# Kernel optimization log

Hardware: AMD Instinct MI355X
Metric: run time of the kernel (lower is better)

Reference implementation:

```python
"""Hybrid decoder trunk: DEPTH layers, each with sandwich-normalised macaron SwiGLU FFNs around a
parallel two-mixer token-mixing sub-layer (stick-breaking attention + differential attention with
rotary), merged by per-channel sigmoid gates (Griffin-style), followed by a gated per-layer input
embedding.

Inputs:
  x         (BATCH, SEQ, D_MODEL) float32   residual stream
  p         (DEPTH, BATCH, SEQ, 256) float32 per-layer input embeddings
  positions (BATCH, SEQ) int32              absolute token positions (rotary)
  stacked per-layer parameters with leading DEPTH axis
Output:
  (BATCH, SEQ, D_MODEL) residual stream after DEPTH layers
"""
import math
import jax, jax.numpy as jnp
from jax import lax
import numpy as np

D_MODEL = 1024
BATCH = 4
SEQ = 4096
DEPTH = 4

PLE_DIM = 256
D_FF = 2816
SB_HEADS = 8
SB_HEAD_DIM = 64
DF_HEADS = 4
DF_QK_DIM = 64
DF_V_DIM = 2 * DF_QK_DIM
SB_W = SB_HEADS * SB_HEAD_DIM
DF_QK_W = DF_HEADS * 2 * DF_QK_DIM
DF_W = DF_HEADS * DF_V_DIM
IN_SPLITS = (SB_W, SB_W, SB_W, DF_QK_W, DF_QK_W, DF_W, D_MODEL, D_MODEL)
D_IN = SB_W * 3 + DF_QK_W * 2 + DF_W + 2 * D_MODEL
BLOCK_Q = 128
ROPE_THETA = 10000.0
NORM_EPS = 1e-6
SUBLN_EPS = 1e-5


def rms_norm(x, g, eps=NORM_EPS):
    xf = x.astype(jnp.float32)
    y = xf * lax.rsqrt(jnp.mean(xf * xf, axis=-1, keepdims=True) + eps)
    return (y * g.astype(jnp.float32)).astype(x.dtype)


def swiglu(x, w_gu, w_down):
    g, u = jnp.split(x @ w_gu, 2, axis=-1)
    return (jax.nn.silu(g) * u) @ w_down


def rope(x, positions):
    half = x.shape[-1] // 2
    inv_freq = ROPE_THETA ** (-jnp.arange(half, dtype=jnp.float32) / half)
    ang = positions.astype(jnp.float32)[..., None] * inv_freq
    cos = jnp.cos(ang)[:, :, None, None, :]
    sin = jnp.sin(ang)[:, :, None, None, :]
    x1 = x[..., :half].astype(jnp.float32)
    x2 = x[..., half:].astype(jnp.float32)
    return jnp.concatenate([x1 * cos - x2 * sin, x2 * cos + x1 * sin], axis=-1).astype(x.dtype)


def to_query_blocks(q):
    b, h, s = q.shape[:3]
    qb = q.reshape((b, h, s // BLOCK_Q, BLOCK_Q) + q.shape[3:])
    return jnp.moveaxis(qb, 2, 0)


def from_query_blocks(o):
    nb, b, h, bq, d = o.shape
    return jnp.moveaxis(o, 0, 2).reshape(b, h, nb * bq, d)


def stick_breaking_attention(q, k, v):
    s_len, d = q.shape[2], q.shape[3]
    scale = 1.0 / math.sqrt(d)
    key_pos = jnp.arange(s_len)

    def one_block(args):
        qi, bi = args
        q_pos = bi * BLOCK_Q + jnp.arange(BLOCK_Q)
        strict = key_pos[None, :] < q_pos[:, None]
        z = jnp.einsum('bhqd,bhkd->bhqk', qi, k).astype(jnp.float32) * scale
        log_one_minus = jnp.where(strict, jax.nn.log_sigmoid(-z), 0.0)
        later = lax.cumsum(log_one_minus, axis=3, reverse=True) - log_one_minus
        w = jnp.where(strict, jnp.exp(jax.nn.log_sigmoid(z) + later), 0.0)
        return jnp.einsum('bhqk,bhkd->bhqd', w.astype(v.dtype), v)

    nb = s_len // BLOCK_Q
    out = lax.map(one_block, (to_query_blocks(q), jnp.arange(nb)))
    return from_query_blocks(out)


def differential_attention(q, k, v, lam):
    s_len, d = q.shape[2], q.shape[4]
    scale = 1.0 / math.sqrt(d)
    key_pos = jnp.arange(s_len)

    def one_block(args):
        qi, bi = args
        q_pos = bi * BLOCK_Q + jnp.arange(BLOCK_Q)
        causal = key_pos[None, :] <= q_pos[:, None]
        z = jnp.einsum('bhqcd,bhkcd->bhcqk', qi, k).astype(jnp.float32) * scale
        z = jnp.where(causal, z, -jnp.inf)
        probs = jax.nn.softmax(z, axis=-1)
        a = probs[:, :, 0] - lam * probs[:, :, 1]
        return jnp.einsum('bhqk,bhkd->bhqd', a.astype(v.dtype), v)

    nb = s_len // BLOCK_Q
    out = lax.map(one_block, (to_query_blocks(q), jnp.arange(nb)))
    return from_query_blocks(out)


def setup_inputs(seed: int = 0) -> dict:
    key = jax.random.key(seed)
    ks = jax.random.split(key, 24)
    f32 = jnp.float32

    def w(k, shape, fan_in):
        return jax.random.normal(k, shape, f32) * (fan_in ** -0.5)

    def gain(k, n):
        return 1.0 + 0.05 * jax.random.normal(k, (DEPTH, n), f32)

    offsets = jax.random.randint(ks[2], (BATCH, 1), 0, SEQ, dtype=jnp.int32)
    positions = (jnp.arange(SEQ, dtype=jnp.int32)[None, :] + offsets).astype(jnp.int32)
    return {
        "x": jax.random.normal(ks[0], (BATCH, SEQ, D_MODEL), f32),
        "p": jax.random.normal(ks[1], (DEPTH, BATCH, SEQ, PLE_DIM), f32),
        "positions": positions,
        "ffn1_pre_g": gain(ks[3], D_MODEL),
        "ffn1_w_gu": w(ks[4], (DEPTH, D_MODEL, 2 * D_FF), D_MODEL),
        "ffn1_w_down": w(ks[5], (DEPTH, D_FF, D_MODEL), D_FF),
        "ffn1_post_g": gain(ks[6], D_MODEL),
        "mix_pre_g": gain(ks[7], D_MODEL),
        "w_in": w(ks[8], (DEPTH, D_MODEL, D_IN), D_MODEL),
        "diff_lambda": 0.1 * jax.random.normal(ks[9], (DEPTH, 4, DF_QK_DIM), f32),
        "diff_subln_g": gain(ks[10], DF_V_DIM),
        "w_branch_sb": w(ks[11], (DEPTH, SB_W, D_MODEL), SB_W),
        "w_branch_diff": w(ks[12], (DEPTH, DF_W, D_MODEL), DF_W),
        "w_out": w(ks[13], (DEPTH, D_MODEL, D_MODEL), D_MODEL),
        "mix_post_g": gain(ks[14], D_MODEL),
        "ffn2_pre_g": gain(ks[15], D_MODEL),
        "ffn2_w_gu": w(ks[16], (DEPTH, D_MODEL, 2 * D_FF), D_MODEL),
        "ffn2_w_down": w(ks[17], (DEPTH, D_FF, D_MODEL), D_FF),
        "ffn2_post_g": gain(ks[18], D_MODEL),
        "ple_pre_g": gain(ks[19], D_MODEL),
        "w_ple_gate": w(ks[20], (DEPTH, D_MODEL, D_MODEL), D_MODEL),
        "w_ple_proj": w(ks[21], (DEPTH, PLE_DIM, D_MODEL), PLE_DIM),
        "ple_post_g": gain(ks[22], D_MODEL),
    }


def reference(x, p, positions,
              ffn1_pre_g, ffn1_w_gu, ffn1_w_down, ffn1_post_g,
              mix_pre_g, w_in, diff_lambda, diff_subln_g, w_branch_sb, w_branch_diff, w_out, mix_post_g,
              ffn2_pre_g, ffn2_w_gu, ffn2_w_down, ffn2_post_g,
              ple_pre_g, w_ple_gate, w_ple_proj, ple_post_g):
    b, s, _ = x.shape
    split_at = [int(o) for o in np.cumsum(IN_SPLITS)[:-1]]
    h = x
    for i in range(DEPTH):
        f = swiglu(rms_norm(h, ffn1_pre_g[i]), ffn1_w_gu[i], ffn1_w_down[i])
        h = h + 0.5 * rms_norm(f, ffn1_post_g[i])

        u = rms_norm(h, mix_pre_g[i])
        sb_q, sb_k, sb_v, df_q, df_k, df_v, g_sb, g_df = jnp.split(u @ w_in[i], split_at, axis=-1)

        heads_sb = lambda t: t.reshape(b, s, SB_HEADS, SB_HEAD_DIM).transpose(0, 2, 1, 3)
        o_sb = stick_breaking_attention(heads_sb(sb_q), heads_sb(sb_k), heads_sb(sb_v))
        y_sb = o_sb.transpose(0, 2, 1, 3).reshape(b, s, SB_W) @ w_branch_sb[i]

        lam_init = 0.8 - 0.6 * math.exp(-0.3 * i)
        lp = diff_lambda[i].astype(jnp.float32)
        lam = jnp.exp(jnp.sum(lp[0] * lp[1])) - jnp.exp(jnp.sum(lp[2] * lp[3])) + lam_init
        dq = rope(df_q.reshape(b, s, DF_HEADS, 2, DF_QK_DIM), positions).transpose(0, 2, 1, 3, 4)
        dk = rope(df_k.reshape(b, s, DF_HEADS, 2, DF_QK_DIM), positions).transpose(0, 2, 1, 3, 4)
        dv = df_v.reshape(b, s, DF_HEADS, DF_V_DIM).transpose(0, 2, 1, 3)
        o_df = differential_attention(dq, dk, dv, lam)
        o_df = rms_norm(o_df, diff_subln_g[i], SUBLN_EPS) * (1.0 - lam_init)
        y_df = o_df.transpose(0, 2, 1, 3).reshape(b, s, DF_W) @ w_branch_diff[i]

        merged = jax.nn.sigmoid(g_sb) * y_sb + jax.nn.sigmoid(g_df) * y_df
        h = h + rms_norm(merged @ w_out[i], mix_post_g[i])

        f = swiglu(rms_norm(h, ffn2_pre_g[i]), ffn2_w_gu[i], ffn2_w_down[i])
        h = h + 0.5 * rms_norm(f, ffn2_post_g[i])

        gate = jax.nn.sigmoid(rms_norm(h, ple_pre_g[i]) @ w_ple_gate[i])
        e = (p[i] @ w_ple_proj[i]) * gate
        h = h + rms_norm(e, ple_post_g[i])
    return h
```

## Files before the change

kernel.hip:

```cpp
#include <hip/hip_runtime.h>
#include <hip/hip_cooperative_groups.h>
#include <cstdio>
#include <cstdint>
#include <cmath>
namespace cg = cooperative_groups;
namespace pg8 {
#define PG8_LAS __attribute__((address_space(3)))
typedef unsigned short bf16_t;
typedef short bf16x8 __attribute__((ext_vector_type(8)));
typedef float f32x4 __attribute__((ext_vector_type(4)));
typedef unsigned u32x4 __attribute__((ext_vector_type(4)));
constexpr int BM = 256, BK = 64, HALF = 128, HTB = HALF * BK * 2  , STAGE_BYTES = 8 * HTB, NXCD = 8, WGM = 8;

__host__ __device__ __forceinline__ int lds_byte(int r, int c) { const int st = (r >> 4) * 2 + (c >> 5), rr = r & 15, cc = c & 31, ob = rr * 64 + cc * 2; return st * 1024 + (ob ^ (((ob >> 9) & 1) << 5)); }
__host__ __device__ __forceinline__ void stage_rc(int b, int& R, int& C) { const int st = b / 1024, sb = b % 1024, swz = sb ^ (((sb >> 9) & 1) << 5); R = (st >> 1) * 16 + swz / 64; C = (st & 1) * 32 + (swz % 64) / 2; }
__host__ __device__ __forceinline__ int perm32(int rho) { const int n = rho >> 4, i = rho & 15; return 8 * (i >> 2) + 4 * n + (i & 3); }

struct Unit { int pm, pn; };
struct Gemm { const bf16_t* A; const bf16_t* Bt; int M, N, K; };

struct StaticOrder {
    int nM, nN, nwg, G, c;
    __host__ __device__ void init(int M, int N, int G_, int c_) { nM = M / BM; nN = N / BM; nwg = nM * nN; G = G_; c = c_; }
    __host__ __device__ bool next(int i, Unit& u) const {
// ... 148 lines not shown
constexpr size_t WS_W = 0, WS_U = 200 * MiB, WS_F = 232 * MiB, WS_P = 264 * MiB, WS_ROPE = 296 * MiB, WS_R = 300 * MiB, WS_END = 492 * MiB;
static_assert(LAYER_W * DEPTH <= WS_CTL && XCD_BAR_WORDS_C * 4 <= CTL_BYTES, "weights fit");
constexpr int LDS_MISC = 131072;
constexpr size_t R_SBQ = 0, R_SBK = 16 * MiB, R_SBV = 32 * MiB, R_DFQ = 48 * MiB, R_DFK = 64 * MiB, R_DFV = 80 * MiB, R_GSB = 96 * MiB, R_GDF = 128 * MiB, R_OSB = 160 * MiB, R_ODF = 176 * MiB;
constexpr size_t R_TMP = 0, R_MRG = 64 * MiB, R_ACT = 0;
constexpr int LDS_BYTES = 147456;
#ifndef PH
#define PH 0xffff
#endif
#ifndef SYNC_REP
#define SYNC_REP 1
#endif
#ifndef ATT_REP
#define ATT_REP 1
#endif
#ifndef ROW_REP
#define ROW_REP 1
#endif
#define GRID_SYNC() do { for (int r_ = 0; r_ < SYNC_REP; ++r_) xcd_barrier(bar); } while (0)

struct Args {
    const void* in[23];
    float* out;
    unsigned char* ws;
    float invf[32];
    float lam_init[4];
};
static_assert(sizeof(Args) % 8 == 0, "no tail padding");

typedef float f32x2_t __attribute__((ext_vector_type(2))); typedef __bf16 bf16x2_t __attribute__((ext_vector_type(2)));
__device__ __forceinline__ unsigned cvtpk(float lo, float hi) { f32x2_t v = {lo, hi}; bf16x2_t b = __builtin_convertvector(v, bf16x2_t); return __builtin_bit_cast(unsigned, b); }
__device__ __forceinline__ float bflo(unsigned w) { return __uint_as_float(w << 16); }
__device__ __forceinline__ float bfhi(unsigned w) { return __uint_as_float(w & 0xffff0000u); }
__device__ __forceinline__ float wave_sum(float v) {
#pragma unroll
    for (int o = 1; o < 64; o <<= 1) v += __shfl_xor(v, o);
    return v;
}
__device__ __forceinline__ float sigmoidf_(float x) { return __builtin_amdgcn_rcpf(1.0f + __expf(-x)); }

namespace pg8 {
typedef f32x4 (acc_t)[2][2][4][2];
__device__ __forceinline__ u32x4 pack8(const f32x4 v0, const f32x4 v1) { u32x4 w; w.x = cvtpk(v0[0], v0[1]); w.y = cvtpk(v0[2], v0[3]); w.z = cvtpk(v1[0], v1[1]); w.w = cvtpk(v1[2], v1[3]); return w; }
__device__ __forceinline__ void unpack8(const u32x4 w, f32x4& v0, f32x4& v1) { v0 = (f32x4){bflo(w.x), bfhi(w.x), bflo(w.y), bfhi(w.y)}; v1 = (f32x4){bflo(w.z), bfhi(w.z), bflo(w.w), bfhi(w.w)}; }

struct EpiPlain {
    static constexpr bool PERM = true, AFTER_DRAIN = false;
    bf16_t* O; int ldc;
    __device__ __forceinline__ void operator()(const f32x4 (&acc)[2][2][4][2], const Unit& u, int wr, int wc, int fr, int fq) const {
        const int row0 = u.pm * BM + wr * 64 + fr, col0 = u.pn * BM + wc * 32 + 8 * fq;
#pragma unroll
        for (int ai = 0; ai < 2; ++ai)
#pragma unroll
            for (int m = 0; m < 4; ++m) { bf16_t* rowp = O + (size_t)(row0 + ai * HALF + m * 16) * ldc + col0;
#pragma unroll
                for (int bj = 0; bj < 2; ++bj) *(u32x4*)(rowp + bj * HALF) = pack8(acc[ai][bj][m][0], acc[ai][bj][m][1]); }
    }
};
struct EpiSwiglu {
    static constexpr bool PERM = true, AFTER_DRAIN = false;
    bf16_t* O; const float* rs;
    __device__ __forceinline__ void operator()(const f32x4 (&acc)[2][2][4][2], const Unit& u, int wr, int wc, int fr, int fq) const {
        const int row0 = u.pm * BM + wr * 64 + fr, col0 = u.pn * HALF + wc * 32 + 8 * fq;
#pragma unroll
        for (int ai = 0; ai < 2; ++ai)
#pragma unroll
            for (int m = 0; m < 4; ++m) { bf16_t* rowp = O + (size_t)(row0 + ai * HALF + m * 16) * DFF + col0; const float rv = rs[row0 + ai * HALF + m * 16];
                f32x4 o[2];
#pragma unroll
                for (int n = 0; n < 2; ++n) { const f32x4 g = acc[ai][0][m][n] * rv, uu = acc[ai][1][m][n] * rv;
#pragma unroll
                    for (int e = 0; e < 4; ++e) o[n][e] = g[e] * sigmoidf_(g[e]) * uu[e]; }
                *(u32x4*)rowp = pack8(o[0], o[1]); }
    }
};
struct EpiWin {
    static constexpr bool PERM = true, AFTER_DRAIN = false;
    bf16_t* R; const float* rope; const float* rs;
    __device__ __forceinline__ void operator()(const f32x4 (&acc)[2][2][4][2], const Unit& u, int wr, int wc, int fr, int fq) const {
        const int pn = u.pn, row0 = u.pm * BM + wr * 64 + fr, cl = wc * 32 + 8 * fq;
        if (pn < 12) {
            const int sec = pn >> 1;
            bf16_t* base = R + (size_t)sec * ((size_t)M * 512) + (pn & 1) * 256 + cl;
            const float sc = (sec == 0) ? 0.125f : ((sec == 3) ? 0.125f * 1.4426950408889634f : 1.0f);
            const bool rp = (sec == 3) || (sec == 4);
#pragma unroll
            for (int ai = 0; ai < 2; ++ai)
#pragma unroll
                for (int m = 0; m < 4; ++m) { const int row = row0 + ai * HALF + m * 16; const float scr_ = sc * rs[row];
                    f32x4 cs0 = {1.f, 0.f, 1.f, 0.f}, cs1 = {1.f, 0.f, 1.f, 0.f};
                    if (rp) { const float* rt = rope + (size_t)row * 64 + (16 * (wc & 1) + 4 * fq) * 2; cs0 = *(const f32x4*)rt; cs1 = *(const f32x4*)(rt + 4); }
                    const f32x4 cc = {cs0[0], cs0[2], cs1[0], cs1[2]}, ss = {cs0[1], cs0[3], cs1[1], cs1[3]};
#pragma unroll
                    for (int bj = 0; bj < 2; ++bj) { const f32x4 x1 = acc[ai][bj][m][0] * scr_, x2 = acc[ai][bj][m][1] * scr_;
                        const f32x4 y1 = x1 * cc - x2 * ss, y2 = x2 * cc + x1 * ss;
                        *(u32x4*)(base + (size_t)row * 512 + bj * HALF) = pack8(y1, y2); } }
        } else {
            const int t = pn - 12;
            bf16_t* base = R + (size_t)6 * ((size_t)M * 512) + (size_t)(t >> 2) * ((size_t)M * 1024) + (t & 3) * 256 + cl;
#pragma unroll
            for (int ai = 0; ai < 2; ++ai)
#pragma unroll
                for (int m = 0; m < 4; ++m) { const int row = row0 + ai * HALF + m * 16; const float rv = rs[row];
#pragma unroll
                    for (int bj = 0; bj < 2; ++bj) { f32x4 v0 = acc[ai][bj][m][0] * rv, v1 = acc[ai][bj][m][1] * rv;
#pragma unroll
                        for (int e = 0; e < 4; ++e) { v0[e] = sigmoidf_(v0[e]); v1[e] = sigmoidf_(v1[e]); }
                        *(u32x4*)(base + (size_t)row * 1024 + bj * HALF) = pack8(v0, v1); } }
        }
    }
};
template <int MODE> struct EpiTwo {
    static constexpr bool PERM = true, AFTER_DRAIN = false;
    bf16_t* tmp; const bf16_t* G; bf16_t* O; const float* rs;
    __device__ __forceinline__ void operator()(const f32x4 (&acc)[2][2][4][2], const Unit& u, int wr, int wc, int fr, int fq) const {
        const int row0 = u.pm * BM + wr * 64 + fr, col0 = u.pn * BM + wc * 32 + 8 * fq;
#pragma unroll
        for (int ai = 0; ai < 2; ++ai)
#pragma unroll
            for (int m = 0; m < 4; ++m) { const size_t off = (size_t)(row0 + ai * HALF + m * 16) * 1024 + col0; const float rv = (MODE == 2) ? rs[row0 + ai * HALF + m * 16] : 1.0f;
#pragma unroll
                for (int bj = 0; bj < 2; ++bj) { f32x4 v0 = acc[ai][bj][m][0] * rv, v1 = acc[ai][bj][m][1] * rv; const size_t o2 = off + bj * HALF;
                    if (MODE == 0 || MODE == 1) { f32x4 g0, g1; unpack8(*(const u32x4*)(G + o2), g0, g1); v0 = v0 * g0; v1 = v1 * g1; }
                    if (MODE == 2) {
#pragma unroll
                        for (int e = 0; e < 4; ++e) { v0[e] = sigmoidf_(v0[e]); v1[e] = sigmoidf_(v1[e]); } }
                    if (MODE == 0 || MODE == 2) { *(u32x4*)(tmp + o2) = pack8(v0, v1); }
                    else { f32x4 t0, t1; unpack8(*(const u32x4*)(tmp + o2), t0, t1);
                        if (MODE == 1) { v0 = v0 + t0; v1 = v1 + t1; } else { v0 = v0 * t0; v1 = v1 * t1; }
                        *(u32x4*)(O + o2) = pack8(v0, v1); } } }
    }
};
}

namespace att {
#define MFMA32(a, b, c) __builtin_amdgcn_mfma_f32_32x32x16_bf16((a), (b), (c), 0, 0, 0)
typedef short v4i16_t __attribute__((ext_vector_type(4)));
__device__ __forceinline__ int crow(int r, int hi) { return (r & 3) + 8 * (r >> 2) + 4 * hi; }
__device__ __forceinline__ s16x4 vtr(LAS const unsigned char* p) { return __builtin_bit_cast(s16x4, __builtin_amdgcn_ds_read_tr16_b64_v4i16((LAS v4i16_t*)p)); }
__device__ __forceinline__ bf16x8 cat8(s16x4 a, s16x4 b) { return (bf16x8){a[0], a[1], a[2], a[3], b[0], b[1], b[2], b[3]}; }
__device__ __forceinline__ bf16x8 packp(const f32x16& p, int s) { u32x4 w; w.x = cvtpk(p[8 * s], p[8 * s + 1]); w.y = cvtpk(p[8 * s + 2], p[8 * s + 3]); w.z = cvtpk(p[8 * s + 4], p[8 * s + 5]); w.w = cvtpk(p[8 * s + 6], p[8 * s + 7]); return __builtin_bit_cast(bf16x8, w); }

__device__ __forceinline__ void df_unit(LAS unsigned char* lds, int b, int h, int qb, const bf16_t* __restrict__ Q, const bf16_t* __restrict__ K, const bf16_t* __restrict__ V, bf16_t* __restrict__ O,
                                        float lam, float oscale, const float* __restrict__ subg) {
    int tid_ = threadIdx.x; asm volatile("" : "+v"(tid_));
    const int tid = tid_, lane = tid & 63, wid = __builtin_amdgcn_readfirstlane(tid >> 6), r32 = lane & 31, hi = lane >> 5;
    const int c = wid >> 2, wq = wid & 3;
    const size_t rowbase = (size_t)b * SEQ;
    const int q0 = qb * 128, qw0 = q0 + 32 * wq, NT = (q0 + 128) / 64;
    const bf16_t* kg = K + (rowbase + lane) * 512 + h * 128 + wid * 8;
    const bf16_t* vg = V + (rowbase + 16 * (wid & 3) + (lane >> 2)) * 512 + h * 128 + (wid >> 2) * 32 + (lane & 3) * 8;
    u32x4 rk1, rk2, rv0, rv1;
#define DF_LOAD(t) do { const size_t off_ = (size_t)(t) * 64 * 512; rk1 = *(const u32x4*)(kg + off_); rk2 = *(const u32x4*)(kg + off_ + 64); rv0 = *(const u32x4*)(vg + off_); rv1 = *(const u32x4*)(vg + off_ + 64); } while (0)
#define DF_STORE(s) do { LAS unsigned char* sb_ = lds + (s) * 32768 + wid * 1024 + lane * 16; *(LAS u32x4*)(sb_) = rk1; *(LAS u32x4*)(sb_ + 8192) = rk2; *(LAS u32x4*)(sb_ + 16384) = rv0; *(LAS u32x4*)(sb_ + 24576) = rv1; } while (0)
    bf16x8 qr[4];
    { const bf16_t* qp = Q + (rowbase + qw0 + r32) * 512 + h * 128 + c * 64 + hi * 8;
#pragma unroll
      for (int d0 = 0; d0 < 4; ++d0) qr[d0] = *(const bf16x8*)(qp + d0 * 16); }
    float m_run = -1e30f, l_run = 0.f;
    f32x16 o[4];
#pragma unroll
    for (int d = 0; d < 4; ++d) o[d] = (f32x16){};
    DF_LOAD(0); DF_STORE(0); __syncthreads();
    for (int kt = 0; kt < NT; ++kt) {
        const int s = kt & 1;
        if (kt + 1 < NT) DF_LOAD(kt + 1);
        if (64 * kt <= qw0 + 31) {
            LAS const unsigned char* kb = lds + s * 32768 + c * 8192 + hi * 1024 + r32 * 16;
            f32x16 p0 = (f32x16){}, p1 = (f32x16){};
#pragma unroll
            for (int d0 = 0; d0 < 4; ++d0) { const bf16x8 a0 = *(LAS const bf16x8*)(kb + d0 * 2048), a1 = *(LAS const bf16x8*)(kb + d0 * 2048 + 512);
                p0 = MFMA32(a0, qr[d0], p0); p1 = MFMA32(a1, qr[d0], p1); }
            if (64 * kt + 63 > qw0) { const int q = qw0 + r32, kb0 = 64 * kt + 4 * hi;
#pragma unroll
                for (int r = 0; r < 16; ++r) { const int key = kb0 + (r & 3) + 8 * (r >> 2); if (key > q) p0[r] = -INFINITY; if (key + 32 > q) p1[r] = -INFINITY; } }
            float mx = fmaxf(p0[0], p1[0]);
#pragma unroll
            for (int r = 1; r < 16; ++r) mx = fmaxf(mx, fmaxf(p0[r], p1[r]));
            mx = fmaxf(mx, __shfl_xor(mx, 32));
            const bool grow = mx > m_run + 8.0f;
            const float mn = grow ? mx : m_run, sc = __builtin_amdgcn_exp2f(m_run - mn);
            m_run = mn;
            float rs = 0.f;
#pragma unroll
            for (int r = 0; r < 16; ++r) { p0[r] = __builtin_amdgcn_exp2f(p0[r] - mn); p1[r] = __builtin_amdgcn_exp2f(p1[r] - mn); rs += p0[r] + p1[r]; }
            rs += __shfl_xor(rs, 32);
            l_run = l_run * sc + rs;
            if (__any(grow)) {
#pragma unroll
                for (int r = 0; r < 16; ++r) { const float f = __shfl(sc, crow(r, hi));
#pragma unroll
                    for (int d = 0; d < 4; ++d) o[d][r] *= f; }
            }
            bf16x8 pa[4]; pa[0] = packp(p0, 0); pa[1] = packp(p0, 1); pa[2] = packp(p1, 0); pa[3] = packp(p1, 1);
            LAS const unsigned char* vb = lds + s * 32768 + 16384 + ((lane >> 4) & 1) * 32 + (lane & 3) * 8 + (4 * hi + ((lane & 15) >> 2)) * 64;
#pragma unroll
            for (int d = 0; d < 4; ++d)
#pragma unroll
                for (int ks = 0; ks < 4; ++ks) { const s16x4 lo = vtr(vb + (d * 4 + ks) * 1024), hh = vtr(vb + (d * 4 + ks) * 1024 + 512); o[d] = MFMA32(pa[ks], cat8(lo, hh), o[d]); }
        }
        if (kt + 1 < NT) DF_STORE(s ^ 1);
        __syncthreads();
    }
#undef DF_LOAD
#undef DF_STORE
    LAS float* ob = (LAS float*)lds;
    const float linv_own = 1.0f / l_run;
    const float wgt = (c == 1) ? -lam : 1.0f;
    if (c == 1) {
#pragma unroll
        for (int r = 0; r < 16; ++r) { const float f = __shfl(linv_own, crow(r, hi)) * wgt; const int row = 32 * wq + crow(r, hi);
#pragma unroll
            for (int d = 0; d < 4; ++d) ob[row * 132 + 32 * d + r32] = o[d][r] * f; }
    }
    __syncthreads();
    if (c == 0) {
#pragma unroll
        for (int r = 0; r < 16; ++r) { const float f = __shfl(linv_own, crow(r, hi)); const int row = 32 * wq + crow(r, hi);
#pragma unroll
            for (int d = 0; d < 4; ++d) ob[row * 132 + 32 * d + r32] += o[d][r] * f; }
    }
    __syncthreads();
    { const int row = tid >> 2, part = tid & 3; const LAS float* rp = ob + row * 132 + part * 32;
      f32x4 v[8]; float ss = 0.f;
#pragma unroll
      for (int j = 0; j < 8; ++j) { v[j] = *(const LAS f32x4*)(rp + 4 * j); ss += (v[j][0] * v[j][0] + v[j][1] * v[j][1]) + (v[j][2] * v[j][2] + v[j][3] * v[j][3]); }
      ss += __shfl_xor(ss, 1); ss += __shfl_xor(ss, 2);
      const float rn = oscale / sqrtf(ss * (1.0f / 128.0f) + 1e-5f);
      bf16_t* op = O + (rowbase + q0 + row) * 512 + h * 128 + part * 32;
#pragma unroll
      for (int j = 0; j < 4; ++j) { const f32x4 g0 = *(const f32x4*)(subg + part * 32 + 8 * j), g1 = *(const f32x4*)(subg + part * 32 + 8 * j + 4);
          const f32x4 a = v[2 * j] * g0 * rn, bb = v[2 * j + 1] * g1 * rn;
          u32x4 w; w.x = cvtpk(a[0], a[1]); w.y = cvtpk(a[2], a[3]); w.z = cvtpk(bb[0], bb[1]); w.w = cvtpk(bb[2], bb[3]);
          *(u32x4*)(op + 8 * j) = w; } }
    __syncthreads();
}

__device__ __forceinline__ void sb_unit(LAS unsigned char* lds, int b, int h, int qb, const bf16_t* __restrict__ Q, const bf16_t* __restrict__ K, const bf16_t* __restrict__ V, bf16_t* __restrict__ O) {
    int tid_ = threadIdx.x; asm volatile("" : "+v"(tid_));
    const int tid = tid_, lane = tid & 63, wid = __builtin_amdgcn_readfirstlane(tid >> 6), r32 = lane & 31, hi = lane >> 5;
    const size_t rowbase = (size_t)b * SEQ;
    const int q0 = qb * 256, qw0 = q0 + 32 * wid, kt_hi = (q0 + 256) / 64 - 1;
    const bf16_t* kg = K + (rowbase + lane) * 512 + h * 64 + wid * 8;
    const bf16_t* vg = V + (rowbase + 16 * (wid & 3) + (lane >> 2)) * 512 + h * 64 + (wid >> 2) * 32 + (lane & 3) * 8;
    LAS unsigned* flags = (LAS unsigned*)(lds + 32768);
    LAS unsigned char* ost = lds + 36864 + wid * 4608;
    u32x4 rk, rv;
#define SB_LOAD(t) do { const size_t off_ = (size_t)(t) * 64 * 512; rk = *(const u32x4*)(kg + off_); rv = *(const u32x4*)(vg + off_); } while (0)
#define SB_STORE(s) do { LAS unsigned char* sb_ = lds + (s) * 16384 + wid * 1024 + lane * 16; *(LAS u32x4*)(sb_) = rk; *(LAS u32x4*)(sb_ + 8192) = rv; } while (0)
    bf16x8 qr[4];
    { const bf16_t* qp = Q + (rowbase + qw0 + r32) * 512 + h * 64 + hi * 8;
#pragma unroll
      for (int d0 = 0; d0 < 4; ++d0) qr[d0] = *(const bf16x8*)(qp + d0 * 16); }
    float carry = 0.f; bool done = false;
    f32x16 o[2]; o[0] = (f32x16){}; o[1] = (f32x16){};
    SB_LOAD(kt_hi); SB_STORE(0); __syncthreads();
    int it = 0;
    for (int kt = kt_hi; kt >= 0; --kt, ++it) {
        const int s = it & 1;
        if (kt > 0) SB_LOAD(kt - 1);
        if (!done && 64 * kt < qw0 + 31) {
            LAS const unsigned char* kb = lds + s * 16384 + hi * 1024 + r32 * 16;
            f32x16 p0 = (f32x16){}, p1 = (f32x16){};
#pragma unroll
            for (int d0 = 0; d0 < 4; ++d0) { const bf16x8 a0 = *(LAS const bf16x8*)(kb + d0 * 2048), a1 = *(LAS const bf16x8*)(kb + d0 * 2048 + 512);
                p0 = MFMA32(a0, qr[d0], p0); p1 = MFMA32(a1, qr[d0], p1); }
            const int q = qw0 + r32, kb0 = 64 * kt + 4 * hi;
            f32x16 L0, L1;
#pragma unroll
            for (int r = 0; r < 16; ++r) { const int key = kb0 + (r & 3) + 8 * (r >> 2);
                { const float z = p0[r], sp = fmaxf(z, 0.f) + __logf(1.0f + __expf(-fabsf(z))); const bool v = key < q; L0[r] = v ? -sp : 0.f; p0[r] = v ? (z - sp) : -1e30f; }
                { const float z = p1[r], sp = fmaxf(z, 0.f) + __logf(1.0f + __expf(-fabsf(z))); const bool v = (key + 32) < q; L1[r] = v ? -sp : 0.f; p1[r] = v ? (z - sp) : -1e30f; } }
            float own[8], par[8], S[8];
#pragma unroll
            for (int j = 0; j < 4; ++j) { own[j] = (L0[4 * j] + L0[4 * j + 1]) + (L0[4 * j + 2] + L0[4 * j + 3]); own[4 + j] = (L1[4 * j] + L1[4 * j + 1]) + (L1[4 * j + 2] + L1[4 * j + 3]); }
#pragma unroll
            for (int j = 0; j < 8; ++j) par[j] = __shfl_xor(own[j], 32);
            S[7] = 0.f;
#pragma unroll
            for (int j = 6; j >= 0; --j) S[j] = S[j + 1] + (own[j + 1] + par[j + 1]);
            const float total = S[0] + (own[0] + par[0]);
#pragma unroll
            for (int j = 0; j < 8; ++j) { const float lg = carry + S[j] + (hi == 0 ? par[j] : 0.f);
                if (j < 4) { const int rb = 4 * j; const float l3 = lg, l2 = l3 + L0[rb + 3], l1 = l2 + L0[rb + 2], l0 = l1 + L0[rb + 1];
                    p0[rb] = __expf(p0[rb] + l0); p0[rb + 1] = __expf(p0[rb + 1] + l1); p0[rb + 2] = __expf(p0[rb + 2] + l2); p0[rb + 3] = __expf(p0[rb + 3] + l3); }
                else { const int rb = 4 * (j - 4); const float l3 = lg, l2 = l3 + L1[rb + 3], l1 = l2 + L1[rb + 2], l0 = l1 + L1[rb + 1];
                    p1[rb] = __expf(p1[rb] + l0); p1[rb + 1] = __expf(p1[rb + 1] + l1); p1[rb + 2] = __expf(p1[rb + 2] + l2); p1[rb + 3] = __expf(p1[rb + 3] + l3); } }
            carry += total;
            bf16x8 pa[4]; pa[0] = packp(p0, 0); pa[1] = packp(p0, 1); pa[2] = packp(p1, 0); pa[3] = packp(p1, 1);
            LAS const unsigned char* vb = lds + s * 16384 + 8192 + ((lane >> 4) & 1) * 32 + (lane & 3) * 8 + (4 * hi + ((lane & 15) >> 2)) * 64;
#pragma unroll
            for (int d = 0; d < 2; ++d)
#pragma unroll
                for (int ks = 0; ks < 4; ++ks) { const s16x4 lo = vtr(vb + (d * 4 + ks) * 1024), hh = vtr(vb + (d * 4 + ks) * 1024 + 512); o[d] = MFMA32(pa[ks], cat8(lo, hh), o[d]); }
            done = __all(carry < -104.0f) != 0;
        }
        if (lane == 0) flags[s * 8 + wid] = done ? 1u : 0u;
        if (kt > 0) SB_STORE(s ^ 1);
        __syncthreads();
        unsigned all = 1u;
#pragma unroll
        for (int w = 0; w < 8; ++w) all &= flags[s * 8 + w];
        if (all) break;
    }
#undef SB_LOAD
#undef SB_STORE
#pragma unroll
    for (int d = 0; d < 2; ++d)
#pragma unroll
        for (int r = 0; r < 16; r += 2) { const unsigned w = cvtpk(o[d][r], o[d][r + 1]);
            *(LAS unsigned short*)(ost + crow(r, hi) * 144 + (32 * d + r32) * 2) = (unsigned short)(w & 0xffffu);
            *(LAS unsigned short*)(ost + crow(r + 1, hi) * 144 + (32 * d + r32) * 2) = (unsigned short)(w >> 16); }
    asm volatile("s_waitcnt lgkmcnt(0)" ::: "memory");
#pragma unroll
    for (int j = 0; j < 4; ++j) { const int idx = lane + 64 * j, row = idx >> 3, ch = idx & 7;
        const u32x4 w = *(LAS const u32x4*)(ost + row * 144 + ch * 16);
        *(u32x4*)(O + (rowbase + qw0 + row) * 512 + h * 64 + ch * 8) = w; }
    __syncthreads();
}
}

__device__ __forceinline__ int dest_row(int mode, int c) {
    if (mode == 1) { return (c < DFF) ? (256 * (c >> 7) + (c & 127)) : (256 * ((c - DFF) >> 7) + 128 + ((c - DFF) & 127)); }
    if (mode == 2) { if (c >= 1536 && c < 2560) { const int j = c & 63, half = j >> 5, q = (j & 31) >> 2, e = j & 3; return (c & ~63) + 8 * q + 4 * half + e; } return c; }
    return c;
}
__device__ __forceinline__ void transpose_item(const float* __restrict__ W, int K, int N, bf16_t* __restrict__ WT, int mode, LAS float* scr, int item, int lane, const float* __restrict__ gk = nullptr) {
    const int nblk = N / 32, kb = item / nblk, nb = item % nblk, k0 = 64 * kb, n0 = 32 * nb;
#pragma unroll 8
    for (int i = 0; i < 32; ++i) { const int kk = 2 * i + (lane >> 5); const float gg = gk ? gk[k0 + kk] : 1.0f; scr[kk * 33 + (lane & 31)] = W[(size_t)(k0 + kk) * N + n0 + (lane & 31)] * gg; }
    asm volatile("s_waitcnt lgkmcnt(0)" ::: "memory");
    const int c = lane & 7;
#pragma unroll
    for (int j = 0; j < 4; ++j) { const int n = (lane >> 3) + 8 * j; const LAS float* s = scr + (8 * c) * 33 + n;
        u32x4 o; o.x = cvtpk(s[0 * 33], s[1 * 33]); o.y = cvtpk(s[2 * 33], s[3 * 33]); o.z = cvtpk(s[4 * 33], s[5 * 33]); o.w = cvtpk(s[6 * 33], s[7 * 33]);
        *(u32x4*)(WT + (size_t)dest_row(mode, n0 + n) * K + k0 + 8 * c) = o; }
    asm volatile("s_waitcnt lgkmcnt(0)" ::: "memory");
}

template <int MODE>
__device__ __forceinline__ void row_pass(const float* __restrict__ xin, bf16_t* __restrict__ H, const bf16_t* __restrict__ F, float coef, const float* __restrict__ gpost, float* __restrict__ rs,
                                         float* __restrict__ fout, int gw, int NGW, int lane_in) {
    int lane = lane_in; asm volatile("" : "+v"(lane));
    f32x4 gp[4];
#pragma unroll
    for (int j = 0; j < 4; ++j) gp[j] = (MODE != 0) ? *(const f32x4*)(gpost + 256 * j + 4 * lane) : (f32x4){0.f, 0.f, 0.f, 0.f};
    for (int m = gw; m < M; m += NGW) {
        f32x4 hv[4];
        if (MODE == 0) {
#pragma unroll
            for (int j = 0; j < 4; ++j) hv[j] = *(const f32x4*)(xin + (size_t)m * DM + 256 * j + 4 * lane);
        } else {
            f32x4 fv[4]; float ss = 0.f;
#pragma unroll
            for (int j = 0; j < 4; ++j) { const u32x2 w = *(const u32x2*)(F + (size_t)m * DM + 256 * j + 4 * lane); fv[j] = (f32x4){bflo(w.x), bfhi(w.x), bflo(w.y), bfhi(w.y)};
                const u32x2 hw = *(const u32x2*)(H + (size_t)m * DM + 256 * j + 4 * lane); hv[j] = (f32x4){bflo(hw.x), bfhi(hw.x), bflo(hw.y), bfhi(hw.y)};
                ss += (fv[j][0] * fv[j][0] + fv[j][1] * fv[j][1]) + (fv[j][2] * fv[j][2] + fv[j][3] * fv[j][3]); }
            const float r = coef / sqrtf(wave_sum(ss) * (1.0f / DM) + 1e-6f);
#pragma unroll
            for (int j = 0; j < 4; ++j) hv[j] = hv[j] + fv[j] * gp[j] * r;
        }
        if (MODE == 2) {
#pragma unroll
            for (int j = 0; j < 4; ++j) *(f32x4*)(fout + (size_t)m * DM + 256 * j + 4 * lane) = hv[j];
        } else {
            float s2 = 0.f;
#pragma unroll
            for (int j = 0; j < 4; ++j) { s2 += (hv[j][0] * hv[j][0] + hv[j][1] * hv[j][1]) + (hv[j][2] * hv[j][2] + hv[j][3] * hv[j][3]);
                u32x2 w; w.x = cvtpk(hv[j][0], hv[j][1]); w.y = cvtpk(hv[j][2], hv[j][3]); *(u32x2*)(H + (size_t)m * DM + 256 * j + 4 * lane) = w; }
            const float r2 = 1.0f / sqrtf(wave_sum(s2) * (1.0f / DM) + 1e-6f);
            if (lane == 0) rs[m] = r2;
        }
    }
}

#define XB_TMO      128
#define XB_XCNT(j)  (256  + 64 * (j))
#define XB_XSUB(j)  (1280 + 64 * (j))
#define XB_XGEN(j)  (2304 + 64 * (j))
#define XB_TOP      3328
#define XB_TOPGEN   3392
#define XCD_BAR_WORDS 3456
#define XB_SPIN_CAP (1u << 18)

__device__ __forceinline__ unsigned xb_ld(unsigned* p)              { return __hip_atomic_load(p, __ATOMIC_RELAXED, __HIP_MEMORY_SCOPE_AGENT); }
__device__ __forceinline__ unsigned xb_add(unsigned* p, unsigned v) { return __hip_atomic_fetch_add(p, v, __ATOMIC_RELAXED, __HIP_MEMORY_SCOPE_AGENT); }
__device__ __forceinline__ unsigned xb_xcc_id() { return (unsigned)__builtin_amdgcn_s_getreg((3 << 11) | 20) & 0xFu; }
#define XB_SPIN(cond, bar) do { unsigned _sp = 0; while (cond) { __builtin_amdgcn_s_sleep(1); \
    if ((++_sp & 255u) == 0u) { if (xb_ld(&(bar)[XB_TMO])) break; if (_sp > XB_SPIN_CAP) { atomicAdd(&(bar)[XB_TMO], 1u); break; } } } } while (0)

struct XcdBarrier {
    unsigned* bar; unsigned x;
    volatile LAS unsigned* st;
};

__device__ __forceinline__ XcdBarrier xcd_barrier_post(unsigned* bar, volatile LAS unsigned* st) {
    XcdBarrier b; b.bar = bar; b.x = xb_xcc_id(); b.st = st;
    if (threadIdx.x == 0) (void)xb_add(&bar[XB_XCNT(b.x)], 1u);
    return b;
}
__device__ __forceinline__ void xcd_barrier_complete(unsigned* bar, unsigned x, unsigned& nloc, unsigned& nx) {
    const unsigned G = gridDim.x * gridDim.y * gridDim.z;
    unsigned sum, cnt, mine, sp = 0u;
    for (;;) {
        sum = 0u; cnt = 0u; mine = 0u;
#pragma unroll
        for (unsigned j = 0; j < 16; ++j) { const unsigned c = xb_ld(&bar[XB_XCNT(j)]); sum += c; cnt += (c > 0u) ? 1u : 0u; mine = (j == x) ? c : mine; }
        if (sum == G) break;
        __builtin_amdgcn_s_sleep(1);
        if ((++sp & 255u) == 0u) { if (xb_ld(&bar[XB_TMO])) break; if (sp > XB_SPIN_CAP) { atomicAdd(&bar[XB_TMO], 1u); break; } }
    }
    nloc = mine > 0u ? mine : 1u; nx = cnt > 0u ? cnt : 1u;
}

__device__ __forceinline__ void xcd_barrier(const XcdBarrier& b) {
    asm volatile("s_waitcnt vmcnt(0)" ::: "memory");
    __syncthreads();
    if (threadIdx.x == 0) {
        unsigned* bar = b.bar;
        __builtin_amdgcn_s_waitcnt(0);
        unsigned nloc = b.st[0], nx = b.st[1];
        if (nloc == 0u) { xcd_barrier_complete(bar, b.x, nloc, nx); b.st[0] = nloc; b.st[1] = nx; }
        const unsigned old = xb_add(&bar[XB_XSUB(b.x)], 1u);
        const unsigned gen = old / nloc;
        if (old + 1u == (gen + 1u) * nloc) {
            __builtin_amdgcn_fence(__ATOMIC_RELEASE, "agent");
            asm volatile("s_waitcnt vmcnt(0)" ::: "memory");
            const unsigned og = xb_add(&bar[XB_TOP], 1u);
            const unsigned tg = og / nx;
            if (og + 1u == (tg + 1u) * nx) xb_add(&bar[XB_TOPGEN], 1u);
            else XB_SPIN(xb_ld(&bar[XB_TOPGEN]) == tg, bar);
            __builtin_amdgcn_fence(__ATOMIC_ACQUIRE, "agent");
            xb_add(&bar[XB_XGEN(b.x)], 1u);
            asm volatile("s_waitcnt vmcnt(0)" ::: "memory");
        } else {
            XB_SPIN(xb_ld(&bar[XB_XGEN(b.x)]) == gen, bar);
            __builtin_amdgcn_fence(__ATOMIC_ACQUIRE, "agent");
            asm volatile("s_waitcnt vmcnt(0)" ::: "memory");
        }
    }
    __syncthreads();
}


__global__ void __launch_bounds__(512, 2) fwd_megakernel(Args a) {
    extern __shared__ __attribute__((aligned(16))) unsigned char lds_raw[];
    LAS unsigned char* lds = (LAS unsigned char*)lds_raw;
    cg::grid_group grid = cg::this_grid();
    const int tid = threadIdx.x, lane = tid & 63, wave = __builtin_amdgcn_readfirstlane(tid >> 6);
    const int G = gridDim.x, bx = blockIdx.x, vcu = (G % 8 == 0) ? (bx % 8) * (G / 8) + bx / 8 : bx;
    const int gw = vcu * 8 + wave, NGW = G * 8;
    unsigned char* ws = a.ws;
    if (tid < 16) ((LAS unsigned*)(lds + LDS_MISC))[tid] = 0u;
    __syncthreads();
// ... 130 lines not shown
```

Measured before the change: 5.114 ms.

## Software-pipeline V reads in attention, use exp2/permlane tricks, batch row-pass rows

In both attention kernels, the QK MFMA work moves into a helper that loads all K fragments first, and V transposed reads are prefetched into double register buffers that alternate with the PV MFMAs. Scheduling barriers enforce this interleave. Stick-breaking attention now works in base 2: the Q scale folds log2e into the projection epilogue, softplus uses exp2/log2 intrinsics, and causal masking only runs on diagonal tiles. Cross-half reductions use permlane32_swap instead of shfl_xor, and the softmax row-sum reduction is deferred to the end. The row_pass kernel handles four rows per wave so their shuffle reductions interleave. The cost is higher register pressure and a changed early-exit threshold.

```diff
diff --git a/kernel.hip b/kernel.hip
--- a/kernel.hip
+++ b/kernel.hip
@@ -254,7 +254,7 @@
         if (pn < 12) {
             const int sec = pn >> 1;
             bf16_t* base = R + (size_t)sec * ((size_t)M * 512) + (pn & 1) * 256 + cl;
-            const float sc = (sec == 0) ? 0.125f : ((sec == 3) ? 0.125f * 1.4426950408889634f : 1.0f);
+            const float sc = (sec == 0 || sec == 3) ? 0.125f * 1.4426950408889634f : 1.0f;
             const bool rp = (sec == 3) || (sec == 4);
 #pragma unroll
             for (int ai = 0; ai < 2; ++ai)
@@ -309,10 +309,29 @@
 #define MFMA32(a, b, c) __builtin_amdgcn_mfma_f32_32x32x16_bf16((a), (b), (c), 0, 0, 0)
 typedef short v4i16_t __attribute__((ext_vector_type(4)));
 __device__ __forceinline__ int crow(int r, int hi) { return (r & 3) + 8 * (r >> 2) + 4 * hi; }
+__device__ __forceinline__ void halves(float v, float& lo, float& hi) { auto rr = __builtin_amdgcn_permlane32_swap(__float_as_uint(v), __float_as_uint(v), false, false); lo = __uint_as_float(rr[0]); hi = __uint_as_float(rr[1]); }
 __device__ __forceinline__ s16x4 vtr(LAS const unsigned char* p) { return __builtin_bit_cast(s16x4, __builtin_amdgcn_ds_read_tr16_b64_v4i16((LAS v4i16_t*)p)); }
 __device__ __forceinline__ bf16x8 cat8(s16x4 a, s16x4 b) { return (bf16x8){a[0], a[1], a[2], a[3], b[0], b[1], b[2], b[3]}; }
 __device__ __forceinline__ bf16x8 packp(const f32x16& p, int s) { u32x4 w; w.x = cvtpk(p[8 * s], p[8 * s + 1]); w.y = cvtpk(p[8 * s + 2], p[8 * s + 3]); w.z = cvtpk(p[8 * s + 4], p[8 * s + 5]); w.w = cvtpk(p[8 * s + 6], p[8 * s + 7]); return __builtin_bit_cast(bf16x8, w); }
 
+#define SCHED_FENCE() __builtin_amdgcn_sched_barrier(0)
+__device__ __forceinline__ void qk_tile(LAS const unsigned char* kb, const bf16x8 (&qr)[4], f32x16& p0, f32x16& p1) {
+    bf16x8 kf[8];
+#pragma unroll
+    for (int d0 = 0; d0 < 4; ++d0) { kf[2 * d0] = *(LAS const bf16x8*)(kb + d0 * 2048); kf[2 * d0 + 1] = *(LAS const bf16x8*)(kb + d0 * 2048 + 512); }
+    SCHED_FENCE();
+    p0 = MFMA32(kf[0], qr[0], (f32x16){}); p1 = MFMA32(kf[1], qr[0], (f32x16){});
+#pragma unroll
+    for (int d0 = 1; d0 < 4; ++d0) { p0 = MFMA32(kf[2 * d0], qr[d0], p0); p1 = MFMA32(kf[2 * d0 + 1], qr[d0], p1); }
+}
+__device__ __forceinline__ void vread8(s16x4 (&dst)[8], LAS const unsigned char* vb, int d) {
+#pragma unroll
+    for (int ks = 0; ks < 4; ++ks) { dst[2 * ks] = vtr(vb + (d * 4 + ks) * 1024); dst[2 * ks + 1] = vtr(vb + (d * 4 + ks) * 1024 + 512); }
+}
+__device__ __forceinline__ void pv4(f32x16& o, const bf16x8 (&pa)[4], const s16x4 (&vf)[8]) {
+#pragma unroll
+    for (int ks = 0; ks < 4; ++ks) o = MFMA32(pa[ks], cat8(vf[2 * ks], vf[2 * ks + 1]), o);
+}
 __device__ __forceinline__ void df_unit(LAS unsigned char* lds, int b, int h, int qb, const bf16_t* __restrict__ Q, const bf16_t* __restrict__ K, const bf16_t* __restrict__ V, bf16_t* __restrict__ O,
                                         float lam, float oscale, const float* __restrict__ subg) {
     int tid_ = threadIdx.x; asm volatile("" : "+v"(tid_));
@@ -328,7 +347,7 @@
     bf16x8 qr[4];
     { const bf16_t* qp = Q + (rowbase + qw0 + r32) * 512 + h * 128 + c * 64 + hi * 8;
 #pragma unroll
-      for (int d0 = 0; d0 < 4; ++d0) qr[d0] = *(const bf16x8*)(qp + d0 * 16); }
+      for (int d0 = 0; d0 < 4; ++d0) { qr[d0] = *(const bf16x8*)(qp + d0 * 16); asm volatile("" : "+v"(qr[d0])); } }
     float m_run = -1e30f, l_run = 0.f;
     f32x16 o[4];
 #pragma unroll
@@ -339,24 +358,25 @@
         if (kt + 1 < NT) DF_LOAD(kt + 1);
         if (64 * kt <= qw0 + 31) {
             LAS const unsigned char* kb = lds + s * 32768 + c * 8192 + hi * 1024 + r32 * 16;
-            f32x16 p0 = (f32x16){}, p1 = (f32x16){};
-#pragma unroll
-            for (int d0 = 0; d0 < 4; ++d0) { const bf16x8 a0 = *(LAS const bf16x8*)(kb + d0 * 2048), a1 = *(LAS const bf16x8*)(kb + d0 * 2048 + 512);
-                p0 = MFMA32(a0, qr[d0], p0); p1 = MFMA32(a1, qr[d0], p1); }
+            LAS const unsigned char* vb = lds + s * 32768 + 16384 + ((lane >> 4) & 1) * 32 + (lane & 3) * 8 + (4 * hi + ((lane & 15) >> 2)) * 64;
+            f32x16 p0, p1;
+            qk_tile(kb, qr, p0, p1);
+            s16x4 va[8], vc[8];
+            vread8(va, vb, 0);
+            SCHED_FENCE();
             if (64 * kt + 63 > qw0) { const int q = qw0 + r32, kb0 = 64 * kt + 4 * hi;
 #pragma unroll
                 for (int r = 0; r < 16; ++r) { const int key = kb0 + (r & 3) + 8 * (r >> 2); if (key > q) p0[r] = -INFINITY; if (key + 32 > q) p1[r] = -INFINITY; } }
             float mx = fmaxf(p0[0], p1[0]);
 #pragma unroll
             for (int r = 1; r < 16; ++r) mx = fmaxf(mx, fmaxf(p0[r], p1[r]));
-            mx = fmaxf(mx, __shfl_xor(mx, 32));
+            { float a_, b_; halves(mx, a_, b_); mx = fmaxf(a_, b_); }
             const bool grow = mx > m_run + 8.0f;
             const float mn = grow ? mx : m_run, sc = __builtin_amdgcn_exp2f(m_run - mn);
             m_run = mn;
             float rs = 0.f;
 #pragma unroll
             for (int r = 0; r < 16; ++r) { p0[r] = __builtin_amdgcn_exp2f(p0[r] - mn); p1[r] = __builtin_amdgcn_exp2f(p1[r] - mn); rs += p0[r] + p1[r]; }
-            rs += __shfl_xor(rs, 32);
             l_run = l_run * sc + rs;
             if (__any(grow)) {
 #pragma unroll
@@ -365,11 +385,11 @@
                     for (int d = 0; d < 4; ++d) o[d][r] *= f; }
             }
             bf16x8 pa[4]; pa[0] = packp(p0, 0); pa[1] = packp(p0, 1); pa[2] = packp(p1, 0); pa[3] = packp(p1, 1);
-            LAS const unsigned char* vb = lds + s * 32768 + 16384 + ((lane >> 4) & 1) * 32 + (lane & 3) * 8 + (4 * hi + ((lane & 15) >> 2)) * 64;
-#pragma unroll
-            for (int d = 0; d < 4; ++d)
-#pragma unroll
-                for (int ks = 0; ks < 4; ++ks) { const s16x4 lo = vtr(vb + (d * 4 + ks) * 1024), hh = vtr(vb + (d * 4 + ks) * 1024 + 512); o[d] = MFMA32(pa[ks], cat8(lo, hh), o[d]); }
+            SCHED_FENCE();
+            vread8(vc, vb, 1); SCHED_FENCE(); pv4(o[0], pa, va); SCHED_FENCE();
+            vread8(va, vb, 2); SCHED_FENCE(); pv4(o[1], pa, vc); SCHED_FENCE();
+            vread8(vc, vb, 3); SCHED_FENCE(); pv4(o[2], pa, va); SCHED_FENCE();
+            pv4(o[3], pa, vc);
         }
         if (kt + 1 < NT) DF_STORE(s ^ 1);
         __syncthreads();
@@ -377,7 +397,8 @@
 #undef DF_LOAD
 #undef DF_STORE
     LAS float* ob = (LAS float*)lds;
-    const float linv_own = 1.0f / l_run;
+    float l_lo, l_hi; halves(l_run, l_lo, l_hi);
+    const float linv_own = 1.0f / (l_lo + l_hi);
     const float wgt = (c == 1) ? -lam : 1.0f;
     if (c == 1) {
 #pragma unroll
@@ -423,7 +444,7 @@
     bf16x8 qr[4];
     { const bf16_t* qp = Q + (rowbase + qw0 + r32) * 512 + h * 64 + hi * 8;
 #pragma unroll
-      for (int d0 = 0; d0 < 4; ++d0) qr[d0] = *(const bf16x8*)(qp + d0 * 16); }
+      for (int d0 = 0; d0 < 4; ++d0) { qr[d0] = *(const bf16x8*)(qp + d0 * 16); asm volatile("" : "+v"(qr[d0])); } }
     float carry = 0.f; bool done = false;
     f32x16 o[2]; o[0] = (f32x16){}; o[1] = (f32x16){};
     SB_LOAD(kt_hi); SB_STORE(0); __syncthreads();
@@ -433,21 +454,28 @@
         if (kt > 0) SB_LOAD(kt - 1);
         if (!done && 64 * kt < qw0 + 31) {
             LAS const unsigned char* kb = lds + s * 16384 + hi * 1024 + r32 * 16;
-            f32x16 p0 = (f32x16){}, p1 = (f32x16){};
-#pragma unroll
-            for (int d0 = 0; d0 < 4; ++d0) { const bf16x8 a0 = *(LAS const bf16x8*)(kb + d0 * 2048), a1 = *(LAS const bf16x8*)(kb + d0 * 2048 + 512);
-                p0 = MFMA32(a0, qr[d0], p0); p1 = MFMA32(a1, qr[d0], p1); }
+            LAS const unsigned char* vb = lds + s * 16384 + 8192 + ((lane >> 4) & 1) * 32 + (lane & 3) * 8 + (4 * hi + ((lane & 15) >> 2)) * 64;
+            f32x16 p0, p1;
+            qk_tile(kb, qr, p0, p1);
+            s16x4 va[8], vc[8];
+            vread8(va, vb, 0); vread8(vc, vb, 1);
+            SCHED_FENCE();
             const int q = qw0 + r32, kb0 = 64 * kt + 4 * hi;
             f32x16 L0, L1;
 #pragma unroll
-            for (int r = 0; r < 16; ++r) { const int key = kb0 + (r & 3) + 8 * (r >> 2);
-                { const float z = p0[r], sp = fmaxf(z, 0.f) + __logf(1.0f + __expf(-fabsf(z))); const bool v = key < q; L0[r] = v ? -sp : 0.f; p0[r] = v ? (z - sp) : -1e30f; }
-                { const float z = p1[r], sp = fmaxf(z, 0.f) + __logf(1.0f + __expf(-fabsf(z))); const bool v = (key + 32) < q; L1[r] = v ? -sp : 0.f; p1[r] = v ? (z - sp) : -1e30f; } }
+            for (int r = 0; r < 16; ++r) {
+                { const float z = p0[r], sp = __builtin_amdgcn_logf(1.0f + __builtin_amdgcn_exp2f(fminf(z, 100.f))); L0[r] = -sp; p0[r] = z - sp; }
+                { const float z = p1[r], sp = __builtin_amdgcn_logf(1.0f + __builtin_amdgcn_exp2f(fminf(z, 100.f))); L1[r] = -sp; p1[r] = z - sp; } }
+            if (64 * kt + 63 >= qw0) {
+#pragma unroll
+                for (int r = 0; r < 16; ++r) { const int key = kb0 + (r & 3) + 8 * (r >> 2);
+                    if (!(key < q)) { L0[r] = 0.f; p0[r] = -1e30f; }
+                    if (!(key + 32 < q)) { L1[r] = 0.f; p1[r] = -1e30f; } } }
             float own[8], par[8], S[8];
 #pragma unroll
             for (int j = 0; j < 4; ++j) { own[j] = (L0[4 * j] + L0[4 * j + 1]) + (L0[4 * j + 2] + L0[4 * j + 3]); own[4 + j] = (L1[4 * j] + L1[4 * j + 1]) + (L1[4 * j + 2] + L1[4 * j + 3]); }
 #pragma unroll
-            for (int j = 0; j < 8; ++j) par[j] = __shfl_xor(own[j], 32);
+            for (int j = 0; j < 8; ++j) { float a_, b_; halves(own[j], a_, b_); par[j] = (__float_as_uint(a_) == __float_as_uint(own[j])) ? b_ : a_; }
             S[7] = 0.f;
 #pragma unroll
             for (int j = 6; j >= 0; --j) S[j] = S[j + 1] + (own[j + 1] + par[j + 1]);
@@ -455,17 +483,14 @@
 #pragma unroll
             for (int j = 0; j < 8; ++j) { const float lg = carry + S[j] + (hi == 0 ? par[j] : 0.f);
                 if (j < 4) { const int rb = 4 * j; const float l3 = lg, l2 = l3 + L0[rb + 3], l1 = l2 + L0[rb + 2], l0 = l1 + L0[rb + 1];
-                    p0[rb] = __expf(p0[rb] + l0); p0[rb + 1] = __expf(p0[rb + 1] + l1); p0[rb + 2] = __expf(p0[rb + 2] + l2); p0[rb + 3] = __expf(p0[rb + 3] + l3); }
+                    p0[rb] = __builtin_amdgcn_exp2f(p0[rb] + l0); p0[rb + 1] = __builtin_amdgcn_exp2f(p0[rb + 1] + l1); p0[rb + 2] = __builtin_amdgcn_exp2f(p0[rb + 2] + l2); p0[rb + 3] = __builtin_amdgcn_exp2f(p0[rb + 3] + l3); }
                 else { const int rb = 4 * (j - 4); const float l3 = lg, l2 = l3 + L1[rb + 3], l1 = l2 + L1[rb + 2], l0 = l1 + L1[rb + 1];
-                    p1[rb] = __expf(p1[rb] + l0); p1[rb + 1] = __expf(p1[rb + 1] + l1); p1[rb + 2] = __expf(p1[rb + 2] + l2); p1[rb + 3] = __expf(p1[rb + 3] + l3); } }
+                    p1[rb] = __builtin_amdgcn_exp2f(p1[rb] + l0); p1[rb + 1] = __builtin_amdgcn_exp2f(p1[rb + 1] + l1); p1[rb + 2] = __builtin_amdgcn_exp2f(p1[rb + 2] + l2); p1[rb + 3] = __builtin_amdgcn_exp2f(p1[rb + 3] + l3); } }
             carry += total;
             bf16x8 pa[4]; pa[0] = packp(p0, 0); pa[1] = packp(p0, 1); pa[2] = packp(p1, 0); pa[3] = packp(p1, 1);
-            LAS const unsigned char* vb = lds + s * 16384 + 8192 + ((lane >> 4) & 1) * 32 + (lane & 3) * 8 + (4 * hi + ((lane & 15) >> 2)) * 64;
-#pragma unroll
-            for (int d = 0; d < 2; ++d)
-#pragma unroll
-                for (int ks = 0; ks < 4; ++ks) { const s16x4 lo = vtr(vb + (d * 4 + ks) * 1024), hh = vtr(vb + (d * 4 + ks) * 1024 + 512); o[d] = MFMA32(pa[ks], cat8(lo, hh), o[d]); }
-            done = __all(carry < -104.0f) != 0;
+            SCHED_FENCE();
+            pv4(o[0], pa, va); pv4(o[1], pa, vc);
+            done = __all(carry < -151.0f) != 0;
         }
         if (lane == 0) flags[s * 8 + wid] = done ? 1u : 0u;
         if (kt > 0) SB_STORE(s ^ 1);
@@ -514,34 +539,60 @@
 __device__ __forceinline__ void row_pass(const float* __restrict__ xin, bf16_t* __restrict__ H, const bf16_t* __restrict__ F, float coef, const float* __restrict__ gpost, float* __restrict__ rs,
                                          float* __restrict__ fout, int gw, int NGW, int lane_in) {
     int lane = lane_in; asm volatile("" : "+v"(lane));
+    constexpr int RB = 4;
     f32x4 gp[4];
 #pragma unroll
     for (int j = 0; j < 4; ++j) gp[j] = (MODE != 0) ? *(const f32x4*)(gpost + 256 * j + 4 * lane) : (f32x4){0.f, 0.f, 0.f, 0.f};
-    for (int m = gw; m < M; m += NGW) {
-        f32x4 hv[4];
+    for (int ck = gw; ck < M / RB; ck += NGW) {
+        const int m0 = ck * RB;
+        f32x4 hv[RB][4]; float red[RB];
         if (MODE == 0) {
 #pragma unroll
-            for (int j = 0; j < 4; ++j) hv[j] = *(const f32x4*)(xin + (size_t)m * DM + 256 * j + 4 * lane);
+            for (int i = 0; i < RB; ++i)
+#pragma unroll
+                for (int j = 0; j < 4; ++j) hv[i][j] = *(const f32x4*)(xin + (size_t)(m0 + i) * DM + 256 * j + 4 * lane);
         } else {
-            f32x4 fv[4]; float ss = 0.f;
-#pragma unroll
-            for (int j = 0; j < 4; ++j) { const u32x2 w = *(const u32x2*)(F + (size_t)m * DM + 256 * j + 4 * lane); fv[j] = (f32x4){bflo(w.x), bfhi(w.x), bflo(w.y), bfhi(w.y)};
-                const u32x2 hw = *(const u32x2*)(H + (size_t)m * DM + 256 * j + 4 * lane); hv[j] = (f32x4){bflo(hw.x), bfhi(hw.x), bflo(hw.y), bfhi(hw.y)};
-                ss += (fv[j][0] * fv[j][0] + fv[j][1] * fv[j][1]) + (fv[j][2] * fv[j][2] + fv[j][3] * fv[j][3]); }
-            const float r = coef / sqrtf(wave_sum(ss) * (1.0f / DM) + 1e-6f);
-#pragma unroll
-            for (int j = 0; j < 4; ++j) hv[j] = hv[j] + fv[j] * gp[j] * r;
+            u32x2 fw[RB][4], hw[RB][4];
+#pragma unroll
+            for (int i = 0; i < RB; ++i)
+#pragma unroll
+                for (int j = 0; j < 4; ++j) { fw[i][j] = *(const u32x2*)(F + (size_t)(m0 + i) * DM + 256 * j + 4 * lane); hw[i][j] = *(const u32x2*)(H + (size_t)(m0 + i) * DM + 256 * j + 4 * lane); }
+            f32x4 fv[RB][4];
+#pragma unroll
+            for (int i = 0; i < RB; ++i) { float ss = 0.f;
+#pragma unroll
+                for (int j = 0; j < 4; ++j) { fv[i][j] = (f32x4){bflo(fw[i][j].x), bfhi(fw[i][j].x), bflo(fw[i][j].y), bfhi(fw[i][j].y)}; hv[i][j] = (f32x4){bflo(hw[i][j].x), bfhi(hw[i][j].x), bflo(hw[i][j].y), bfhi(hw[i][j].y)};
+                    ss += (fv[i][j][0] * fv[i][j][0] + fv[i][j][1] * fv[i][j][1]) + (fv[i][j][2] * fv[i][j][2] + fv[i][j][3] * fv[i][j][3]); }
+                red[i] = ss; }
+#pragma unroll
+            for (int o = 1; o < 64; o <<= 1)
+#pragma unroll
+                for (int i = 0; i < RB; ++i) red[i] += __shfl_xor(red[i], o);
+#pragma unroll
+            for (int i = 0; i < RB; ++i) { const float r = coef / sqrtf(red[i] * (1.0f / DM) + 1e-6f);
+#pragma unroll
+                for (int j = 0; j < 4; ++j) hv[i][j] = hv[i][j] + fv[i][j] * gp[j] * r; }
         }
         if (MODE == 2) {
 #pragma unroll
-            for (int j = 0; j < 4; ++j) *(f32x4*)(fout + (size_t)m * DM + 256 * j + 4 * lane) = hv[j];
+            for (int i = 0; i < RB; ++i)
+#pragma unroll
+                for (int j = 0; j < 4; ++j) *(f32x4*)(fout + (size_t)(m0 + i) * DM + 256 * j + 4 * lane) = hv[i][j];
         } else {
-            float s2 = 0.f;
-#pragma unroll
-            for (int j = 0; j < 4; ++j) { s2 += (hv[j][0] * hv[j][0] + hv[j][1] * hv[j][1]) + (hv[j][2] * hv[j][2] + hv[j][3] * hv[j][3]);
-                u32x2 w; w.x = cvtpk(hv[j][0], hv[j][1]); w.y = cvtpk(hv[j][2], hv[j][3]); *(u32x2*)(H + (size_t)m * DM + 256 * j + 4 * lane) = w; }
-            const float r2 = 1.0f / sqrtf(wave_sum(s2) * (1.0f / DM) + 1e-6f);
-            if (lane == 0) rs[m] = r2;
+#pragma unroll
+            for (int i = 0; i < RB; ++i) { float s2 = 0.f;
+#pragma unroll
+                for (int j = 0; j < 4; ++j) { s2 += (hv[i][j][0] * hv[i][j][0] + hv[i][j][1] * hv[i][j][1]) + (hv[i][j][2] * hv[i][j][2] + hv[i][j][3] * hv[i][j][3]);
+                    u32x2 w; w.x = cvtpk(hv[i][j][0], hv[i][j][1]); w.y = cvtpk(hv[i][j][2], hv[i][j][3]); *(u32x2*)(H + (size_t)(m0 + i) * DM + 256 * j + 4 * lane) = w; }
+                red[i] = s2; }
+#pragma unroll
+            for (int o = 1; o < 64; o <<= 1)
+#pragma unroll
+                for (int i = 0; i < RB; ++i) red[i] += __shfl_xor(red[i], o);
+            if (lane < RB) { float v = red[0];
+#pragma unroll
+                for (int i = 1; i < RB; ++i) v = (lane == i) ? red[i] : v;
+                rs[m0 + lane] = 1.0f / sqrtf(v * (1.0f / DM) + 1e-6f); }
         }
     }
 }
```

Measured after the change: 4.895 ms. 1.04x faster.
